# Performance work log

Hardware: AMD Instinct MI355X
Metric: run time of the kernel (lower is better)

Reference implementation:

```python
"""Hybrid decoder block with parallel head groups (Hymba-style integration).

One layer: x -> x + W_out[ SSD_group(n) || ShortConv_group(n) ],  n = RMSNorm(x)
           h -> h + SwiGLU(RMSNorm(h)); output = RMSNorm_final(h).
Both head groups read the same normalised input through ONE combined input
projection whose columns are partitioned among the groups; their outputs are
concatenated over head groups and mixed by ONE output projection.

Inputs:  x (BATCH, SEQ, D_MODEL) float32, plus per-layer weights stacked over DEPTH.
Output:  (BATCH, SEQ, D_MODEL).
"""
import jax, jax.numpy as jnp
from jax import lax
import numpy as np

D_MODEL = 2048
BATCH = 4
SEQ = 4096
DEPTH = 1

D_SSM = D_MODEL
SSM_HEADDIM = 64
SSM_HEADS = D_SSM // SSM_HEADDIM
SSM_GROUPS = 8
SSM_STATE = 128
SSM_CONV = 4
CHUNK = 128
DT_MIN = 1e-3
DT_MAX = 1e-1
D_CONV = D_MODEL
SHORT_CONV = 3
D_MIX = D_SSM + D_CONV
D_FF = -(-(8 * D_MODEL) // (3 * 256)) * 256
EPS = 1e-5

D_XBC = D_SSM + 2 * SSM_GROUPS * SSM_STATE
OFF_Z = 0
OFF_XBC = OFF_Z + D_SSM
OFF_DT = OFF_XBC + D_XBC
OFF_CB = OFF_DT + SSM_HEADS
OFF_CC = OFF_CB + D_CONV
OFF_CX = OFF_CC + D_CONV
D_IN = OFF_CX + D_CONV


def _rmsnorm(x, g):
    xf = x.astype(jnp.float32)
    y = xf * lax.rsqrt(jnp.mean(xf * xf, axis=-1, keepdims=True) + EPS)
    return (y * g.astype(jnp.float32)).astype(x.dtype)


def _causal_dwconv(u, w):
    """Depthwise causal conv over positions. u (B,S,C), w (K,C): y_t = sum_k w[k] u_{t-K+1+k}."""
    K = w.shape[0]
    S = u.shape[1]
    up = jnp.pad(u, ((0, 0), (K - 1, 0), (0, 0)))
    y = up[:, K - 1:K - 1 + S] * w[K - 1]
    for k in range(K - 1):
        y = y + up[:, k:k + S] * w[k]
    return y


def _ssd_chunked(xh, dt, A, Bm, Cm):
    """Mamba-2 SSD: h_t = exp(dt_t A) h_{t-1} + dt_t x_t B_t^T,  y_t = C_t h_t.
    xh (b,S,H,P), dt (b,S,H) f32, A (H,) f32, Bm/Cm (b,S,G,N). Returns (b,S,H,P) f32."""
    b, S, H, P = xh.shape
    G, N = Bm.shape[2], Bm.shape[3]
    R = H // G
    nc = S // CHUNK
    f32 = jnp.float32
    X = (xh.astype(f32) * dt[..., None]).reshape(b, nc, CHUNK, G, R, P)
    dA = jnp.moveaxis((dt * A).reshape(b, nc, CHUNK, G, R), 2, -1)
    Bc = Bm.astype(f32).reshape(b, nc, CHUNK, G, N)
    Cc = Cm.astype(f32).reshape(b, nc, CHUNK, G, N)
    dA_cs = jnp.cumsum(dA, axis=-1)
    causal = jnp.tril(jnp.ones((CHUNK, CHUNK), dtype=bool))
    seg = dA_cs[..., :, None] - dA_cs[..., None, :]
    L = jnp.exp(jnp.where(causal, seg, -jnp.inf))
    CB = jnp.einsum('bclgn,bcsgn->bcgls', Cc, Bc)
    M = CB[:, :, :, None] * L
    y_diag = jnp.einsum('bcgrls,bcsgrp->bclgrp', M, X)
    decay_states = jnp.exp(dA_cs[..., -1:] - dA_cs)
    states = jnp.einsum('bclgn,bcgrl,bclgrp->bcgrpn', Bc, decay_states, X)
    chunk_decay = jnp.exp(dA_cs[..., -1])

    def step(h, inp):
        dec, st = inp
        return h * dec[..., None, None] + st, h

    h0 = jnp.zeros((b, G, R, P, N), f32)
    _, prev = lax.scan(step, h0, (jnp.moveaxis(chunk_decay, 1, 0), jnp.moveaxis(states, 1, 0)))
    prev = jnp.moveaxis(prev, 0, 1)
    y_off = jnp.einsum('bclgn,bcgrpn,bcgrl->bclgrp', Cc, prev, jnp.exp(dA_cs))
    return (y_diag + y_off).reshape(b, S, H, P)


def _ssd_group(z, xbc, dt_raw, conv_w, conv_b, dt_bias, A_log, Dskip, norm_g):
    b, S, _ = z.shape
    xbc = jax.nn.silu(_causal_dwconv(xbc, conv_w) + conv_b)
    xs = xbc[..., :D_SSM].reshape(b, S, SSM_HEADS, SSM_HEADDIM)
    Bm = xbc[..., D_SSM:D_SSM + SSM_GROUPS * SSM_STATE].reshape(b, S, SSM_GROUPS, SSM_STATE)
    Cm = xbc[..., D_SSM + SSM_GROUPS * SSM_STATE:].reshape(b, S, SSM_GROUPS, SSM_STATE)
    dt = jax.nn.softplus(dt_raw.astype(jnp.float32) + dt_bias.astype(jnp.float32))
    A = -jnp.exp(A_log.astype(jnp.float32))
    y = _ssd_chunked(xs, dt, A, Bm, Cm)
    y = y + Dskip.astype(jnp.float32)[:, None] * xs.astype(jnp.float32)
    y = y.reshape(b, S, D_SSM).astype(z.dtype)
    return _rmsnorm(y * jax.nn.silu(z), norm_g)


def _shortconv_group(gb, gc, u, conv_w):
    return gb * _causal_dwconv(gc * u, conv_w)


def setup_inputs(seed: int = 0) -> dict:
    key = jax.random.key(seed)
    ks = jax.random.split(key, 16)
    f32 = jnp.float32
    nrm = lambda k, shape, s: jax.random.normal(k, shape, f32) * s
    x = jax.random.normal(ks[0], (BATCH, SEQ, D_MODEL), f32)
    norm_mix_g = 1.0 + nrm(ks[1], (DEPTH, D_MODEL), 0.02)
    w_in = nrm(ks[2], (DEPTH, D_MODEL, D_IN), D_MODEL ** -0.5)
    ssm_conv_w = nrm(ks[3], (DEPTH, SSM_CONV, D_XBC), SSM_CONV ** -0.5)
    ssm_conv_b = nrm(ks[4], (DEPTH, D_XBC), 0.02)
    dt0 = jnp.exp(jax.random.uniform(ks[5], (DEPTH, SSM_HEADS), f32)
                  * (np.log(DT_MAX) - np.log(DT_MIN)) + np.log(DT_MIN))
    ssm_dt_bias = dt0 + jnp.log(-jnp.expm1(-dt0))
    ssm_A_log = jnp.log(jax.random.uniform(ks[6], (DEPTH, SSM_HEADS), f32, 1.0, 16.0))
    ssm_D = 1.0 + nrm(ks[7], (DEPTH, SSM_HEADS), 0.1)
    ssm_norm_g = 1.0 + nrm(ks[8], (DEPTH, D_SSM), 0.02)
    sc_conv_w = nrm(ks[9], (DEPTH, SHORT_CONV, D_CONV), SHORT_CONV ** -0.5)
    w_out = nrm(ks[10], (DEPTH, D_MIX, D_MODEL), D_MIX ** -0.5)
    norm_ffn_g = 1.0 + nrm(ks[11], (DEPTH, D_MODEL), 0.02)
    w_gate = nrm(ks[12], (DEPTH, D_MODEL, D_FF), D_MODEL ** -0.5)
    w_up = nrm(ks[13], (DEPTH, D_MODEL, D_FF), D_MODEL ** -0.5)
    w_down = nrm(ks[14], (DEPTH, D_FF, D_MODEL), D_FF ** -0.5)
    norm_final_g = 1.0 + nrm(ks[15], (D_MODEL,), 0.02)
    return {"x": x, "norm_mix_g": norm_mix_g, "w_in": w_in, "ssm_conv_w": ssm_conv_w,
            "ssm_conv_b": ssm_conv_b, "ssm_dt_bias": ssm_dt_bias, "ssm_A_log": ssm_A_log,
            "ssm_D": ssm_D, "ssm_norm_g": ssm_norm_g, "sc_conv_w": sc_conv_w, "w_out": w_out,
            "norm_ffn_g": norm_ffn_g, "w_gate": w_gate, "w_up": w_up, "w_down": w_down,
            "norm_final_g": norm_final_g}


def reference(x, norm_mix_g, w_in, ssm_conv_w, ssm_conv_b, ssm_dt_bias, ssm_A_log, ssm_D,
              ssm_norm_g, sc_conv_w, w_out, norm_ffn_g, w_gate, w_up, w_down, norm_final_g):
    h = x
    for l in range(DEPTH):
        n = _rmsnorm(h, norm_mix_g[l])
        proj = jnp.einsum('bsd,de->bse', n, w_in[l])
        y_ssm = _ssd_group(proj[..., OFF_Z:OFF_XBC], proj[..., OFF_XBC:OFF_DT],
                           proj[..., OFF_DT:OFF_CB], ssm_conv_w[l], ssm_conv_b[l],
                           ssm_dt_bias[l], ssm_A_log[l], ssm_D[l], ssm_norm_g[l])
        y_sc = _shortconv_group(proj[..., OFF_CB:OFF_CC], proj[..., OFF_CC:OFF_CX],
                                proj[..., OFF_CX:D_IN], sc_conv_w[l])
        y_mix = jnp.concatenate([y_ssm, y_sc], axis=-1)
        h = h + jnp.einsum('bse,ed->bsd', y_mix, w_out[l])
        n2 = _rmsnorm(h, norm_ffn_g[l])
        g = jnp.einsum('bsd,df->bsf', n2, w_gate[l])
        u = jnp.einsum('bsd,df->bsf', n2, w_up[l])
        h = h + jnp.einsum('bsf,fd->bsd', jax.nn.silu(g) * u, w_down[l])
    return _rmsnorm(h, norm_final_g)
```

## Files before the change

kernel.hip:

```cpp
#include <hip/hip_runtime.h>
#include <hip/hip_cooperative_groups.h>
#include <cstdio>
namespace cg = cooperative_groups;

#define LAS __attribute__((address_space(3)))
typedef unsigned short bf16_t;
typedef short bf16x8 __attribute__((ext_vector_type(8)));
typedef float f32x4 __attribute__((ext_vector_type(4)));
typedef unsigned u32x4 __attribute__((ext_vector_type(4)));
typedef unsigned u32x2 __attribute__((ext_vector_type(2)));

constexpr int M_ = 16384, D_ = 2048, DIN = 12320, NPROJ = 12288, DFF = 5632, DMIX = 4096, NGU = 11264;
constexpr int SEQ = 4096;
constexpr float EPS = 1e-5f;
constexpr int LDS_BYTES = 159744;
#ifndef PROBE_PHASE
#define PROBE_PHASE -1
#endif
#define NREP(k) ((PROBE_PHASE == (k)) ? 1 + (p.ph_hi < 100) : 1)
constexpr int TAB_OFF = 131072;

constexpr size_t WS_PROJ = 0;
constexpr size_t WS_R = (size_t)M_ * NPROJ * 2;
constexpr size_t WS_XN = WS_R;
constexpr size_t WS_BTIN = WS_R + (size_t)M_ * D_ * 2;
constexpr size_t WS_YMIX = WS_R;
constexpr size_t WS_H1F = 0;
constexpr size_t WS_H1B = (size_t)M_ * D_ * 4;
constexpr size_t WS_HFF = WS_H1B + (size_t)M_ * D_ * 2;
constexpr size_t WS_SSQ3 = WS_HFF + (size_t)M_ * DFF * 2;
constexpr size_t WS_NEED = WS_R + (size_t)M_ * DMIX * 2;
constexpr size_t DO_BTOUT = 0;
constexpr size_t DO_BTGU = (size_t)D_ * DMIX * 2;
constexpr size_t DO_BTDN = DO_BTGU + (size_t)NGU * D_ * 2;
constexpr size_t DO_DT = DO_BTDN + (size_t)D_ * DFF * 2;
constexpr size_t DO_SSQ1 = DO_DT + (size_t)M_ * 32 * 4;
constexpr size_t DO_SSQ2 = DO_SSQ1 + (size_t)M_ * 32 * 4;
static_assert(DO_SSQ2 + (size_t)M_ * 32 * 4 <= (size_t)M_ * D_ * 4, "d_out scratch");
static_assert(WS_SSQ3 + (size_t)M_ * 32 * 4 <= WS_R, "ws overlay");

struct Params {
    const float* x; const float* norm_mix_g; const float* w_in; const float* ssm_conv_w; const float* ssm_conv_b;
    const float* ssm_dt_bias; const float* ssm_A_log; const float* ssm_D; const float* ssm_norm_g; const float* sc_conv_w;
    const float* w_out; const float* norm_ffn_g; const float* w_gate; const float* w_up; const float* w_down; const float* norm_final_g;
    float* out; unsigned char* ws; int ph_lo, ph_hi;
};

typedef float f32x2_t __attribute__((ext_vector_type(2)));
typedef __bf16 bf16x2_t __attribute__((ext_vector_type(2)));
__device__ __forceinline__ unsigned cvt_pk_bf16(float lo, float hi) { const f32x2_t v = {lo, hi}; return __builtin_bit_cast(unsigned, __builtin_convertvector(v, bf16x2_t)); }
__device__ __forceinline__ float bflo(unsigned u) { return __uint_as_float(u << 16); }
__device__ __forceinline__ float bfhi(unsigned u) { return __uint_as_float(u & 0xffff0000u); }
__device__ __forceinline__ int lane_id() { int l; asm volatile("v_mbcnt_lo_u32_b32 %0, -1, 0\n\tv_mbcnt_hi_u32_b32 %0, -1, %0" : "=v"(l)); return l; }
__device__ __forceinline__ float silu_f(float v) { return v * __builtin_amdgcn_rcpf(1.0f + __expf(-v)); }

__device__ __forceinline__ size_t ssq_idx(int row, int part) { return ((size_t)(row >> 5) * 32 + part) * 32 + (row & 31); }

namespace pg8 {
constexpr int BM = 256, BK = 64, HALF = 128, HTB = HALF * BK * 2, STAGE_BYTES = 8 * HTB, NXCD = 8, WGM = 8;
__device__ __forceinline__ int lds_byte(int r, int c) { const int st = (r >> 4) * 2 + (c >> 5), rr = r & 15, cc = c & 31, ob = rr * 64 + cc * 2; return st * 1024 + (ob ^ (((ob >> 9) & 1) << 5)); }
__device__ __forceinline__ void stage_rc(int b, int& R, int& C) { const int st = b / 1024, sb = b % 1024, swz = sb ^ (((sb >> 9) & 1) << 5); R = (st >> 1) * 16 + swz / 64; C = (st & 1) * 32 + (swz % 64) / 2; }
__device__ __forceinline__ int perm32(int rho) { const int n = rho >> 4, i = rho & 15; return 8 * (i >> 2) + 4 * n + (i & 3); }
struct Unit { int pm, pn; };
struct Gemm { const bf16_t* A; const bf16_t* Bt; int M, N, K; };
struct StaticOrder {
    int nM, nN, nwg, G, c;
    __device__ void init(int M, int N, int G_, int c_) { nM = M / BM; nN = N / BM; nwg = nM * nN; G = G_; c = c_; }
    __device__ bool next(int i, Unit& u) const {
        const long L = (long)i * G + c; if (L >= nwg) return false;
        int wgid = (int)L; { const int q = nwg / NXCD, r = nwg % NXCD, xcd = wgid % NXCD, off = wgid / NXCD; wgid = (xcd < r ? xcd * (q + 1) : r * (q + 1) + (xcd - r) * q) + off; }
        const int nig = WGM * nN, gid = wgid / nig, fm = gid * WGM, gsz = (nM - fm) < WGM ? (nM - fm) : WGM;
        u.pm = fm + ((wgid % nig) % gsz); u.pn = (wgid % nig) / gsz; return true;
    }
};
template <class Epi>
__device__ __forceinline__ void gemm_phase(LAS unsigned char* lds, const Gemm g, const StaticOrder& S, const Epi& E, int wv) {
    const int wid = wv, lane = lane_id(), tid = wid * 64 + lane, wr = wid >> 2, wc = wid & 3, fr = lane & 15, fq = lane >> 4;
    const int K = g.K, nt = K / BK;
    unsigned voffA[2], voffB[2];
#pragma unroll
    for (int i = 0; i < 2; ++i) { int R, C; stage_rc(tid * 16 + i * 8192, R, C); const int Rb = (R & ~31) + perm32(R & 31);
        voffA[i] = (unsigned)(R * K + C) * 2u; voffB[i] = (unsigned)(Rb * K + C) * 2u; }
    const size_t kstep = (size_t)(BK * 2);
    const size_t hstep = (size_t)HALF * K * 2;
    const size_t tstep = 2 * hstep;
    const unsigned ldsw = (unsigned)wid * 1024u;
    const int aoff = lds_byte(wr * 64 + fr, fq * 8), boff = lds_byte(wc * 32 + fr, fq * 8);
#define PG8_SA(b, h) (((b) * 2 + (h)) * HTB)
#define PG8_SB(b, h) ((4 + (b) * 2 + (h)) * HTB)
#define PG8_STAGE(bufoff, gbase, voff) do { _Pragma("unroll") for (int _i = 0; _i < 2; ++_i) \
        __builtin_amdgcn_global_load_lds((const unsigned*)((const char*)(gbase) + (voff)[_i]), (LAS unsigned*)(lds + (bufoff) + ldsw + _i * 8192), 16, 0, 0); } while (0)
#define PG8_LDA(dst, b, h) do { _Pragma("unroll") for (int m = 0; m < 4; ++m) _Pragma("unroll") for (int k = 0; k < 2; ++k) dst[m][k] = *(const LAS bf16x8*)(lds + PG8_SA(b, h) + aoff + m * 2048 + k * 1024); } while (0)
#define PG8_LDB(dst, b, h) do { _Pragma("unroll") for (int n = 0; n < 2; ++n) _Pragma("unroll") for (int k = 0; k < 2; ++k) dst[n][k] = *(const LAS bf16x8*)(lds + PG8_SB(b, h) + boff + n * 2048 + k * 1024); } while (0)
#define PG8_MMA(ai, bj, At, Bt) do { __builtin_amdgcn_s_setprio(1); _Pragma("unroll") for (int m = 0; m < 4; ++m) _Pragma("unroll") for (int n = 0; n < 2; ++n) _Pragma("unroll") for (int k = 0; k < 2; ++k) \
        acc[ai][bj][m][n] = __builtin_amdgcn_mfma_f32_16x16x32_bf16(Bt[n][k], At[m][k], acc[ai][bj][m][n], 0, 0, 0); __builtin_amdgcn_s_setprio(0); } while (0)
#define PG8_WAIT_V(n) asm volatile("s_waitcnt vmcnt(" #n ")" ::: "memory")
#define PG8_WAIT_L(n) asm volatile("s_waitcnt lgkmcnt(" #n ")" ::: "memory")
#define PG8_BAR __builtin_amdgcn_s_barrier()
#define PG8_SCHED __builtin_amdgcn_sched_barrier(0)
    Unit cur, nxt; int ui = 0;
    if (!S.next(0, cur)) return;
    f32x4 acc[2][2][4][2];
#pragma unroll
    for (int a = 0; a < 2; ++a)
#pragma unroll
        for (int b = 0; b < 2; ++b)
#pragma unroll
            for (int m = 0; m < 4; ++m)
#pragma unroll
                for (int n = 0; n < 2; ++n) acc[a][b][m][n] = (f32x4){0.f, 0.f, 0.f, 0.f};
    bf16x8 At[4][2], B0[2][2], B1[2][2];
    const char* cA = (const char*)g.A + (size_t)cur.pm * tstep; const char* cB = (const char*)g.Bt + (size_t)cur.pn * tstep;
    if constexpr (Epi::HAS_TAB) {
        Unit uu; for (int i = 0; i < 28 && S.next(i, uu); ++i) E.prep(uu, (LAS float*)(lds + TAB_OFF + i * 1024), tid);
    }
    PG8_STAGE(PG8_SB(0, 0), cB, voffB); PG8_STAGE(PG8_SB(0, 1), cB + hstep, voffB); PG8_STAGE(PG8_SA(0, 0), cA, voffA); PG8_STAGE(PG8_SA(0, 1), cA + hstep, voffA);
    if (wr == 1) PG8_BAR;
    PG8_WAIT_V(2); PG8_BAR;
    PG8_STAGE(PG8_SB(1, 0), cB + kstep, voffB); PG8_STAGE(PG8_SA(1, 0), cA + kstep, voffA); PG8_STAGE(PG8_SB(1, 1), cB + hstep + kstep, voffB);
    PG8_WAIT_V(6); PG8_BAR;
    for (;;) {
        const bool has_next = S.next(ui + 1, nxt);
        const char* nA = has_next ? (const char*)g.A + (size_t)nxt.pm * tstep : cA; const char* nB = has_next ? (const char*)g.Bt + (size_t)nxt.pn * tstep : cB;
        LAS const float* tabc = (LAS const float*)(lds + TAB_OFF + ui * 1024);
        for (int t = 0; t < nt; t += 2) {
            const bool last = (t == nt - 2);
            const char* a1 = cA + (size_t)(t + 1) * kstep;
            const char* a2 = last ? nA : cA + (size_t)(t + 2) * kstep; const char* b2 = last ? nB : cB + (size_t)(t + 2) * kstep;
            const char* a3 = a2 + kstep; const char* b3 = b2 + kstep;
            if constexpr (Epi::MID_T >= 0) { if (t == Epi::MID_T) {
#pragma unroll
                for (int ai = 0; ai < 2; ++ai)
#pragma unroll
                    for (int m = 0; m < 4; ++m) { const float s = tabc[ai * HALF + wr * 64 + m * 16 + fr];
#pragma unroll
                        for (int bj = 0; bj < 2; ++bj)
#pragma unroll
                            for (int n = 0; n < 2; ++n) acc[ai][bj][m][n] *= s; } } }
            PG8_LDB(B0, 0, 0); PG8_LDB(B1, 0, 1); PG8_SCHED; PG8_LDA(At, 0, 0); PG8_STAGE(PG8_SA(1, 1), a1 + hstep, voffA);
            PG8_WAIT_V(8); PG8_WAIT_L(0); PG8_BAR; PG8_MMA(0, 0, At, B0); PG8_MMA(0, 1, At, B1); PG8_BAR; PG8_SCHED;
            PG8_LDA(At, 0, 1); PG8_STAGE(PG8_SB(0, 0), b2, voffB); PG8_STAGE(PG8_SB(0, 1), b2 + hstep, voffB); PG8_STAGE(PG8_SA(0, 0), a2, voffA);
            PG8_WAIT_V(8); PG8_WAIT_L(0); PG8_BAR; PG8_MMA(1, 0, At, B0); PG8_MMA(1, 1, At, B1); PG8_BAR; PG8_SCHED;
            PG8_LDB(B0, 1, 0); PG8_LDB(B1, 1, 1); PG8_SCHED; PG8_LDA(At, 1, 0); PG8_STAGE(PG8_SA(0, 1), a2 + hstep, voffA);
            PG8_WAIT_V(8); PG8_WAIT_L(0); PG8_BAR; PG8_MMA(0, 0, At, B0); PG8_MMA(0, 1, At, B1); PG8_BAR; PG8_SCHED;
            PG8_LDA(At, 1, 1); PG8_STAGE(PG8_SB(1, 0), b3, voffB); PG8_STAGE(PG8_SB(1, 1), b3 + hstep, voffB); PG8_STAGE(PG8_SA(1, 0), a3, voffA);
            PG8_WAIT_V(8); PG8_WAIT_L(0); PG8_BAR; PG8_MMA(1, 0, At, B0); PG8_MMA(1, 1, At, B1); PG8_BAR; PG8_SCHED;
        }
        if (wr == 0) PG8_BAR;
        E(acc, cur, tabc, wr, wc, fr, fq);
        if (!has_next) break;
#pragma unroll
        for (int a = 0; a < 2; ++a)
#pragma unroll
            for (int b = 0; b < 2; ++b)
#pragma unroll
                for (int m = 0; m < 4; ++m)
#pragma unroll
                    for (int n = 0; n < 2; ++n) acc[a][b][m][n] = (f32x4){0.f, 0.f, 0.f, 0.f};
        cur = nxt; cA = nA; cB = nB; ++ui;
        if (wr == 1) PG8_BAR;
    }
    PG8_WAIT_V(0);
    PG8_BAR;
#undef PG8_SA
#undef PG8_SB
#undef PG8_STAGE
#undef PG8_LDA
#undef PG8_LDB
#undef PG8_MMA
#undef PG8_WAIT_V
#undef PG8_WAIT_L
#undef PG8_BAR
#undef PG8_SCHED
}
}

__device__ __forceinline__ void rstd_table(const float* ssq, int row0, LAS float* tab, int t) {
    const int r = t >> 1, hf = t & 1;
    const float* p = ssq + ssq_idx(row0 + r, hf * 16);
    float s = 0.f;
#pragma unroll
    for (int i = 0; i < 16; ++i) s += p[i * 32];
    s += __shfl_xor(s, 1);
    if (!hf) tab[r] = rsqrtf(s * (1.0f / 2048.0f) + EPS);
}

struct EpiProj {
    static constexpr bool HAS_TAB = false; static constexpr int MID_T = -1;
    bf16_t* O;
    __device__ __forceinline__ void prep(const pg8::Unit&, LAS float*, int) const {}
    __device__ __forceinline__ void operator()(const f32x4 (&acc)[2][2][4][2], const pg8::Unit& u, LAS const float*, int wr, int wc, int fr, int fq) const {
        const int row0 = u.pm * 256 + wr * 64 + fr, col0 = u.pn * 256 + wc * 32 + 8 * fq;
#pragma unroll
        for (int ai = 0; ai < 2; ++ai)
#pragma unroll
            for (int m = 0; m < 4; ++m) { bf16_t* rowp = O + (size_t)(row0 + ai * 128 + m * 16) * NPROJ + col0;
#pragma unroll
// ... 95 lines not shown
#pragma unroll
        for (int i = 0; i < 8; ++i) { v[i] = xr[lane + 64 * i]; ss += (v[i][0] * v[i][0] + v[i][1] * v[i][1]) + (v[i][2] * v[i][2] + v[i][3] * v[i][3]); }
#pragma unroll
        for (int o = 32; o >= 1; o >>= 1) ss += __shfl_xor(ss, o);
        const float rstd = rsqrtf(ss * (1.0f / 2048.0f) + EPS);
#pragma unroll
        for (int i = 0; i < 8; ++i) { const f32x4 g4 = ((const f32x4*)p.norm_mix_g)[lane + 64 * i];
            u32x2 w; w.x = cvt_pk_bf16(v[i][0] * rstd * g4[0], v[i][1] * rstd * g4[1]); w.y = cvt_pk_bf16(v[i][2] * rstd * g4[2], v[i][3] * rstd * g4[3]);
            *(u32x2*)(xn + (size_t)row * D_ + 4 * (lane + 64 * i)) = w; }
    }
    constexpr int U_IN = 16 * 193;
    for (int u = blockIdx.x; u < U_IN; u += G) {
        const int kt = u & 15, jt = u >> 4, j0 = jt * 64; const int jvalid = (jt == 192) ? 32 : 64;
        const int c0 = j0 < 6144 ? j0 : (j0 < 12288 ? j0 + 32 : 6144);
        p0_tile(t, p.w_in, DIN, kt * 128, c0, jvalid, bt_in, D_, j0, nullptr, 0, tid);
    }
}
__device__ void wconv_units(const Params& p, LAS unsigned char* lds, int first, int stride, int wv) {
    const int tid = wv * 64 + lane_id();
    LAS float* t = (LAS float*)lds;
    bf16_t* bt_out = (bf16_t*)((unsigned char*)p.out + DO_BTOUT);
    bf16_t* bt_gu = (bf16_t*)((unsigned char*)p.out + DO_BTGU);
    bf16_t* bt_dn = (bf16_t*)((unsigned char*)p.out + DO_BTDN);
    constexpr int U_OUT = 32 * 32, U_GU = 16 * 176, U_DN = 44 * 32;
    for (int u = first; u < U_OUT + U_GU + U_DN; u += stride) {
        if (u < U_OUT) { const int v = u, kt = v & 31, jt = v >> 5;
            p0_tile(t, p.w_out, D_, kt * 128, jt * 64, 64, bt_out, DMIX, jt * 64, p.ssm_norm_g, 2048, tid); }
        else if (u < U_OUT + U_GU) { const int v = u - U_OUT, kt = v & 15, jt = v >> 4, j0 = jt * 64, pn = j0 >> 8, r0 = j0 & 255;
            p0_tile(t, r0 < 128 ? p.w_gate : p.w_up, DFF, kt * 128, 128 * pn + (r0 & 127), 64, bt_gu, D_, j0, p.norm_ffn_g, 2048, tid); }
        else { const int v = u - U_OUT - U_GU, kt = v % 44, jt = v / 44;
            p0_tile(t, p.w_down, D_, kt * 128, jt * 64, 64, bt_dn, DFF, jt * 64, nullptr, 0, tid); }
    }
}

__device__ void dt_units(const Params& p, LAS unsigned char* lds, int wv) {
    const int lane = lane_id(), w = wv, tid = wv * 64 + lane, fr = lane & 15, fq = lane >> 4;
    const bf16_t* xn = (const bf16_t*)(p.ws + WS_XN);
    const bf16_t* bt = (const bf16_t*)(p.ws + WS_BTIN) + (size_t)NPROJ * D_;
    float* dt = (float*)((unsigned char*)p.out + DO_DT);
    LAS float* red = (LAS float*)lds;
    for (int rb = blockIdx.x; rb < M_ / 64; rb += gridDim.x) {
        const int row0 = rb * 64;
        f32x4 acc[4][2];
#pragma unroll
        for (int m = 0; m < 4; ++m)
#pragma unroll
            for (int n = 0; n < 2; ++n) acc[m][n] = (f32x4){0.f, 0.f, 0.f, 0.f};
#pragma unroll 2
        for (int ks = 0; ks < 8; ++ks) {
            const int kb = w * 256 + ks * 32 + fq * 8;
            bf16x8 a[4], b[2];
#pragma unroll
            for (int m = 0; m < 4; ++m) a[m] = *(const bf16x8*)(xn + (size_t)(row0 + 16 * m + fr) * D_ + kb);
#pragma unroll
            for (int n = 0; n < 2; ++n) b[n] = *(const bf16x8*)(bt + (size_t)(16 * n + fr) * D_ + kb);
#pragma unroll
            for (int m = 0; m < 4; ++m)
#pragma unroll
                for (int n = 0; n < 2; ++n) acc[m][n] = __builtin_amdgcn_mfma_f32_16x16x32_bf16(a[m], b[n], acc[m][n], 0, 0, 0);
        }
#pragma unroll
        for (int m = 0; m < 4; ++m)
#pragma unroll
            for (int n = 0; n < 2; ++n)
#pragma unroll
                for (int j = 0; j < 4; ++j) red[w * 2048 + (16 * m + 4 * fq + j) * 32 + 16 * n + fr] = acc[m][n][j];
        __syncthreads();
        {
            const int idx = tid * 4, r = idx >> 5, c = idx & 31;
            f32x4 s = (f32x4){0.f, 0.f, 0.f, 0.f};
#pragma unroll
            for (int ww = 0; ww < 8; ++ww) s += *(LAS const f32x4*)(red + ww * 2048 + idx);
            const f32x4 bias = *(const f32x4*)(p.ssm_dt_bias + c);
            f32x4 o;
#pragma unroll
            for (int j = 0; j < 4; ++j) { const float v = s[j] + bias[j]; o[j] = v > 20.f ? v : log1pf(expf(v)); }
            *(f32x4*)(dt + (size_t)(row0 + r) * 32 + c) = o;
        }
        __syncthreads();
    }
}

__device__ void bc_conv_phase(const Params& p, LAS unsigned char* lds, int wv) {
    const int tid = wv * 64 + lane_id(), cv = tid & 3, run = tid >> 2;
    bf16_t* proj = (bf16_t*)(p.ws + WS_PROJ);
    LAS u32x4* stash = (LAS u32x4*)lds;
    for (int sq = blockIdx.x; sq < 4 * 64; sq += gridDim.x) {
        const int b = sq >> 6, slab = sq & 63;
        const int xcol = 2048 + slab * 32 + cv * 8;
        float wk[4][8], bs[8];
#pragma unroll
        for (int k = 0; k < 4; ++k) { const f32x4 a = *(const f32x4*)(p.ssm_conv_w + k * 4096 + xcol), c = *(const f32x4*)(p.ssm_conv_w + k * 4096 + xcol + 4);
#pragma unroll
            for (int j = 0; j < 4; ++j) { wk[k][j] = a[j]; wk[k][4 + j] = c[j]; } }
        { const f32x4 a = *(const f32x4*)(p.ssm_conv_b + xcol), c = *(const f32x4*)(p.ssm_conv_b + xcol + 4);
#pragma unroll
          for (int j = 0; j < 4; ++j) { bs[j] = a[j]; bs[4 + j] = c[j]; } }
        __syncthreads();
#pragma unroll 1
        for (int tile = 0; tile < 8; ++tile) {
            bf16_t* base = proj + (size_t)(b * SEQ + tile * 512 + run * 4) * NPROJ + 2048 + xcol;
            u32x4 raw[7];
#pragma unroll
            for (int r = 0; r < 7; ++r) {
                const int row = run * 4 + r - 3;
                if (row >= 0) raw[r] = *(const u32x4*)(base + (long)(r - 3) * NPROJ);
                else raw[r] = (tile == 0) ? (u32x4){0u, 0u, 0u, 0u} : stash[(row + 3) * 4 + cv];
            }
            u32x4 ov[4];
#pragma unroll
            for (int j = 0; j < 4; ++j) {
                float o[8];
#pragma unroll
                for (int q = 0; q < 4; ++q) {
                    const unsigned x0 = raw[j][q], x1 = raw[j + 1][q], x2 = raw[j + 2][q], x3 = raw[j + 3][q];
                    o[2 * q] = silu_f(bs[2 * q] + wk[0][2 * q] * bflo(x0) + wk[1][2 * q] * bflo(x1) + wk[2][2 * q] * bflo(x2) + wk[3][2 * q] * bflo(x3));
                    o[2 * q + 1] = silu_f(bs[2 * q + 1] + wk[0][2 * q + 1] * bfhi(x0) + wk[1][2 * q + 1] * bfhi(x1) + wk[2][2 * q + 1] * bfhi(x2) + wk[3][2 * q + 1] * bfhi(x3));
                }
                ov[j].x = cvt_pk_bf16(o[0], o[1]); ov[j].y = cvt_pk_bf16(o[2], o[3]); ov[j].z = cvt_pk_bf16(o[4], o[5]); ov[j].w = cvt_pk_bf16(o[6], o[7]);
            }
            asm volatile("s_waitcnt vmcnt(0) lgkmcnt(0)" ::: "memory");
            __syncthreads();
            if (run == 127) { stash[0 * 4 + cv] = raw[4]; stash[1 * 4 + cv] = raw[5]; stash[2 * 4 + cv] = raw[6]; }
#pragma unroll
            for (int j = 0; j < 4; ++j) *(u32x4*)(base + (long)j * NPROJ) = ov[j];
            __syncthreads();
        }
    }
}

constexpr int SROW = 272;
constexpr int L_CM = 0, L_BM = 34816, L_BDT = 69632, L_XT = 104448, L_HB = 121856  , L_CS = 156672, L_DT = 157184, L_CW = 157696  ;
__device__ __forceinline__ int swz_off(int row, int kblk) { return row * SROW + ((kblk ^ ((row >> 3) & 7)) << 4); }
__device__ __forceinline__ void ssd_load(u32x4 (&raw)[5], const bf16_t* base, bool first, int l0) {
#pragma unroll
    for (int r = 0; r < 5; ++r) raw[r] = (first && (l0 + r - 3) < 0) ? (u32x4){0u, 0u, 0u, 0u} : *(const u32x4*)(base + (long)(r - 3) * NPROJ);
}
template <int GI>
__device__ __forceinline__ void ssd_conv(LAS unsigned char* lds, const u32x4 (&raw)[5], int cv, int l0, float sa, float sb) {
    LAS const f32x4* cw = (LAS const f32x4*)(lds + L_CW) + cv * 10;
    float o0[8], o1[8];
#pragma unroll
    for (int hq = 0; hq < 2; ++hq) {
        const f32x4 w0 = cw[0 + hq], w1 = cw[2 + hq], w2 = cw[4 + hq], w3 = cw[6 + hq], bs = cw[8 + hq];
#pragma unroll
        for (int e2 = 0; e2 < 2; ++e2) {
            const int q = hq * 2 + e2;
            const unsigned x0 = raw[0][q], x1 = raw[1][q], x2 = raw[2][q], x3 = raw[3][q], x4 = raw[4][q];
            const int ea = e2 * 2, eb = e2 * 2 + 1;
            const float va = bs[ea] + w0[ea] * bflo(x0) + w1[ea] * bflo(x1) + w2[ea] * bflo(x2) + w3[ea] * bflo(x3);
            const float vb = bs[eb] + w0[eb] * bfhi(x0) + w1[eb] * bfhi(x1) + w2[eb] * bfhi(x2) + w3[eb] * bfhi(x3);
            const float ua = bs[ea] + w0[ea] * bflo(x1) + w1[ea] * bflo(x2) + w2[ea] * bflo(x3) + w3[ea] * bflo(x4);
            const float ub = bs[eb] + w0[eb] * bfhi(x1) + w1[eb] * bfhi(x2) + w2[eb] * bfhi(x3) + w3[eb] * bfhi(x4);
            o0[2 * q] = silu_f(va); o0[2 * q + 1] = silu_f(vb); o1[2 * q] = silu_f(ua); o1[2 * q + 1] = silu_f(ub);
        }
    }
    if (GI == 0) {
#pragma unroll
        for (int e = 0; e < 8; ++e) { const int prow = cv * 8 + e;
            *(LAS unsigned*)(lds + L_XT + swz_off(prow, l0 >> 3) + (l0 & 7) * 2) = cvt_pk_bf16(o0[e] * sa, o1[e] * sb); }
    } else {
        u32x4 w0; w0.x = cvt_pk_bf16(o0[0], o0[1]); w0.y = cvt_pk_bf16(o0[2], o0[3]); w0.z = cvt_pk_bf16(o0[4], o0[5]); w0.w = cvt_pk_bf16(o0[6], o0[7]);
        u32x4 w1; w1.x = cvt_pk_bf16(o1[0], o1[1]); w1.y = cvt_pk_bf16(o1[2], o1[3]); w1.z = cvt_pk_bf16(o1[4], o1[5]); w1.w = cvt_pk_bf16(o1[6], o1[7]);
        const int nb = ((GI - 1) & 1) * 64 + cv * 8;
        if (GI < 3) {
            *(LAS u32x4*)(lds + L_BM + l0 * SROW + nb * 2) = w0; *(LAS u32x4*)(lds + L_BM + (l0 + 1) * SROW + nb * 2) = w1;
#pragma unroll
            for (int e = 0; e < 8; ++e) { const int nrow = nb + e;
                *(LAS unsigned*)(lds + L_BDT + swz_off(nrow, l0 >> 3) + (l0 & 7) * 2) = cvt_pk_bf16(o0[e] * sa, o1[e] * sb); }
        } else {
            *(LAS u32x4*)(lds + L_CM + l0 * SROW + nb * 2) = w0; *(LAS u32x4*)(lds + L_CM + (l0 + 1) * SROW + nb * 2) = w1;
        }
    }
}
template <int GI>
__device__ __forceinline__ void ssd_put(LAS unsigned char* lds, const u32x4 (&rw)[2], int cv, int l0, float sa, float sb) {
    const int nb = ((GI - 1) & 1) * 64 + cv * 8;
    if (GI < 3) {
        *(LAS u32x4*)(lds + L_BM + l0 * SROW + nb * 2) = rw[0]; *(LAS u32x4*)(lds + L_BM + (l0 + 1) * SROW + nb * 2) = rw[1];
#pragma unroll
        for (int q = 0; q < 4; ++q) {
            *(LAS unsigned*)(lds + L_BDT + swz_off(nb + 2 * q, l0 >> 3) + (l0 & 7) * 2) = cvt_pk_bf16(bflo(rw[0][q]) * sa, bflo(rw[1][q]) * sb);
            *(LAS unsigned*)(lds + L_BDT + swz_off(nb + 2 * q + 1, l0 >> 3) + (l0 & 7) * 2) = cvt_pk_bf16(bfhi(rw[0][q]) * sa, bfhi(rw[1][q]) * sb);
        }
    } else {
        *(LAS u32x4*)(lds + L_CM + l0 * SROW + nb * 2) = rw[0]; *(LAS u32x4*)(lds + L_CM + (l0 + 1) * SROW + nb * 2) = rw[1];
    }
}
__device__ void ssd_unit(const Params& p, LAS unsigned char* lds, int b, int h, int wv) {
    const int lane = lane_id(), w = wv, tid = wv * 64 + lane, fr = lane & 15, fq = lane >> 4;
    const int g = h >> 2;
    const bf16_t* proj = (const bf16_t*)(p.ws + WS_PROJ);
    const float* dtg = (const float*)((const unsigned char*)p.out + DO_DT);
    bf16_t* ymix = (bf16_t*)(p.ws + WS_YMIX);
    float* ssq1 = (float*)((unsigned char*)p.out + DO_SSQ1);
    LAS float* CSv = (LAS float*)(lds + L_CS);
    LAS float* DTv = (LAS float*)(lds + L_DT);
    LAS float* CW = (LAS float*)(lds + L_CW);
    const float Aneg = -__expf(p.ssm_A_log[h]);
    const float Dh = p.ssm_D[h];
    for (int idx = tid; idx < 320; idx += 512) {
        const int e = idx & 7, k = (idx >> 3) % 5, cvi = idx / 40;
        const int xcol = h * 64 + cvi * 8 + e;
        CW[idx] = (k < 4) ? p.ssm_conv_w[k * 4096 + xcol] : p.ssm_conv_b[xcol];
    }
    for (int idx = tid; idx < 64 * 17; idx += 512) *(LAS u32x4*)(lds + L_HB + idx * 16) = (u32x4){0u, 0u, 0u, 0u};
    f32x4 Hacc[4];
#pragma unroll
// ... 84 lines not shown
            if (ks < nks2) { const bf16x8 mf = *(LAS const bf16x8*)(lds + L_CM + lrow * SROW + (32 * ks + 8 * fq) * 2);
#pragma unroll
                for (int pt = 0; pt < 4; ++pt) y[pt] = __builtin_amdgcn_mfma_f32_16x16x32_bf16(xf[pt], mf, y[pt], 0, 0, 0); }
            const bf16x8 bdf = *(LAS const bf16x8*)(lds + L_BDT + swz_off(16 * w + fr, 4 * ks + fq));
#pragma unroll
            for (int pt = 0; pt < 4; ++pt) Hacc[pt] = __builtin_amdgcn_mfma_f32_16x16x32_bf16(bdf, xf[pt], Hacc[pt], 0, 0, 0);
        }
#pragma unroll
        for (int pt = 0; pt < 4; ++pt) { u32x2 wv2; wv2.x = cvt_pk_bf16(Hacc[pt][0], Hacc[pt][1]); wv2.y = cvt_pk_bf16(Hacc[pt][2], Hacc[pt][3]);
            *(LAS u32x2*)(lds + hb_nxt + (16 * pt + fr) * SROW + (16 * w + 4 * fq) * 2) = wv2; }
        { float ss = 0.f; const size_t orow = (size_t)(row0 + lrow);
#pragma unroll
          for (int pt = 0; pt < 4; ++pt) {
            const float z0 = bflo(zr[pt].x), z1 = bfhi(zr[pt].x), z2 = bflo(zr[pt].y), z3 = bfhi(zr[pt].y);
            const float v0 = y[pt][0] * silu_f(z0), v1 = y[pt][1] * silu_f(z1), v2 = y[pt][2] * silu_f(z2), v3 = y[pt][3] * silu_f(z3);
            ss += (v0 * v0 + v1 * v1) + (v2 * v2 + v3 * v3);
            u32x2 wv; wv.x = cvt_pk_bf16(v0, v1); wv.y = cvt_pk_bf16(v2, v3);
            *(u32x2*)(ymix + orow * DMIX + h * 64 + 16 * pt + 4 * fq) = wv; }
          ss += __shfl_xor(ss, 16); ss += __shfl_xor(ss, 32);
          if (fq == 0) ssq1[ssq_idx((int)orow, h)] = ss; }
        __syncthreads();
    }
}
__device__ void sc_unit(const Params& p, int unit, int wv) {
    const int tid = wv * 64 + lane_id(), cvx = tid & 255, th = tid >> 8;
    const bf16_t* proj = (const bf16_t*)(p.ws + WS_PROJ);
    bf16_t* ymix = (bf16_t*)(p.ws + WS_YMIX);
    const int t0 = unit * 64 + th * 32, c0 = cvx * 8;
    float w0[8], w1[8], w2[8];
    { const f32x4* a = (const f32x4*)(p.sc_conv_w + c0); const f32x4* bq = (const f32x4*)(p.sc_conv_w + 2048 + c0); const f32x4* cq = (const f32x4*)(p.sc_conv_w + 4096 + c0);
#pragma unroll
      for (int q = 0; q < 2; ++q) { const f32x4 x0 = a[q], x1 = bq[q], x2 = cq[q];
#pragma unroll
        for (int j = 0; j < 4; ++j) { w0[q * 4 + j] = x0[j]; w1[q * 4 + j] = x1[j]; w2[q * 4 + j] = x2[j]; } } }
    float pm1[8], pm2[8];
#pragma unroll
    for (int e = 0; e < 8; ++e) { pm1[e] = 0.f; pm2[e] = 0.f; }
    if ((t0 & (SEQ - 1)) != 0) {
        const bf16_t* r2 = proj + (size_t)(t0 - 2) * NPROJ, * r1 = proj + (size_t)(t0 - 1) * NPROJ;
        const u32x4 c2 = *(const u32x4*)(r2 + 8192 + c0), x2 = *(const u32x4*)(r2 + 10240 + c0), c1 = *(const u32x4*)(r1 + 8192 + c0), x1 = *(const u32x4*)(r1 + 10240 + c0);
#pragma unroll
        for (int q = 0; q < 4; ++q) { pm2[2 * q] = bflo(c2[q]) * bflo(x2[q]); pm2[2 * q + 1] = bfhi(c2[q]) * bfhi(x2[q]); pm1[2 * q] = bflo(c1[q]) * bflo(x1[q]); pm1[2 * q + 1] = bfhi(c1[q]) * bfhi(x1[q]); }
    }
#pragma unroll 4
    for (int i = 0; i < 32; ++i) {
        const bf16_t* r = proj + (size_t)(t0 + i) * NPROJ;
        const u32x4 gb = *(const u32x4*)(r + 6144 + c0), gc = *(const u32x4*)(r + 8192 + c0), gx = *(const u32x4*)(r + 10240 + c0);
        float o[8];
#pragma unroll
        for (int q = 0; q < 4; ++q) {
            const float pa = bflo(gc[q]) * bflo(gx[q]), pb = bfhi(gc[q]) * bfhi(gx[q]);
            o[2 * q] = bflo(gb[q]) * (w0[2 * q] * pm2[2 * q] + w1[2 * q] * pm1[2 * q] + w2[2 * q] * pa);
            o[2 * q + 1] = bfhi(gb[q]) * (w0[2 * q + 1] * pm2[2 * q + 1] + w1[2 * q + 1] * pm1[2 * q + 1] + w2[2 * q + 1] * pb);
            pm2[2 * q] = pm1[2 * q]; pm2[2 * q + 1] = pm1[2 * q + 1]; pm1[2 * q] = pa; pm1[2 * q + 1] = pb;
        }
        u32x4 wv; wv.x = cvt_pk_bf16(o[0], o[1]); wv.y = cvt_pk_bf16(o[2], o[3]); wv.z = cvt_pk_bf16(o[4], o[5]); wv.w = cvt_pk_bf16(o[6], o[7]);
        *(u32x4*)(ymix + (size_t)(t0 + i) * DMIX + 2048 + c0) = wv;
    }
}
__device__ void phase2(const Params& p, LAS unsigned char* lds, int wv) {
    const int G = gridDim.x, bid = blockIdx.x;
    const bool split = G >= 256;
    if (!split || bid < 128) { for (int u = bid; u < 128; u += (split ? 128 : G)) ssd_unit(p, lds, u >> 5, u & 31, wv); }
    if (!split || bid >= 128) { for (int u = (split ? bid - 128 : bid); u < M_ / 64; u += (split ? G - 128 : G)) sc_unit(p, u, wv); }
    if (!split || bid >= 128) wconv_units(p, lds, split ? bid - 128 : bid, split ? G - 128 : G, wv);
}

__device__ void phase6(const Params& p, int wv) {
    const int lane = lane_id(), wave = wv;
    const float* h2 = (const float*)(p.ws + WS_H1F);
    const float* ssq3 = (const float*)(p.ws + WS_SSQ3);
    for (int row = blockIdx.x * 8 + wave; row < M_; row += gridDim.x * 8) {
        float s = (lane < 32) ? ssq3[ssq_idx(row, lane)] : 0.f;
#pragma unroll
        for (int o = 32; o >= 1; o >>= 1) s += __shfl_xor(s, o);
        const float rstd = rsqrtf(s * (1.0f / 2048.0f) + EPS);
        const f32x4* hr = (const f32x4*)(h2 + (size_t)row * D_);
        f32x4* orow = (f32x4*)(p.out + (size_t)row * D_);
#pragma unroll
        for (int i = 0; i < 8; ++i) { const f32x4 v = hr[lane + 64 * i], g4 = ((const f32x4*)p.norm_final_g)[lane + 64 * i]; orow[lane + 64 * i] = v * rstd * g4; }
    }
}

__global__ void __launch_bounds__(512) hymba_fwd(Params p) {
    extern __shared__ __attribute__((aligned(16))) unsigned char shm[];
    LAS unsigned char* lds = (LAS unsigned char*)shm;
    cg::grid_group grid = cg::this_grid();
    const int lo = p.ph_lo, hi = p.ph_hi;
    const int wv = __builtin_amdgcn_readfirstlane(threadIdx.x >> 6);
#ifdef DBG_CLEAR
    for (int i = threadIdx.x; i < LDS_BYTES / 16; i += 512) *(LAS u32x4*)(lds + i * 16) = (u32x4){0u, 0u, 0u, 0u};
    __syncthreads();
#endif
#define IN(k) (lo <= (k) && (k) < hi)
#define SEAM(k) do { if (IN(k) && IN((k) + 1)) { \
        asm volatile("s_waitcnt vmcnt(0) lgkmcnt(0)" ::: "memory"); __syncthreads();                 \
        if (wv == 0) { __builtin_amdgcn_fence(__ATOMIC_RELEASE, "agent"); asm volatile("s_waitcnt vmcnt(0)" ::: "memory"); }     \
        grid.sync(); \
        if (wv == 0) { __builtin_amdgcn_fence(__ATOMIC_ACQUIRE, "agent"); asm volatile("s_waitcnt vmcnt(0)" ::: "memory"); }     \
        __syncthreads(); } } while (0)
    if (IN(0)) for (int rep = 0; rep < NREP(0); ++rep) phase0(p, lds, wv);
    SEAM(0);
    if (IN(1)) for (int rep = 0; rep < NREP(1); ++rep) {
        pg8::Gemm g{(const bf16_t*)(p.ws + WS_XN), (const bf16_t*)(p.ws + WS_BTIN), M_, NPROJ, D_}; pg8::StaticOrder S; S.init(M_, NPROJ, gridDim.x, blockIdx.x);
        EpiProj E{(bf16_t*)(p.ws + WS_PROJ)};
        pg8::gemm_phase<EpiProj>(lds, g, S, E, wv);
        dt_units(p, lds, wv);
    }
    SEAM(1);
    if (IN(2)) bc_conv_phase(p, lds, wv);
    SEAM(2);
    if (IN(3)) for (int rep = 0; rep < NREP(3); ++rep) phase2(p, lds, wv);
    SEAM(3);
    if (IN(4)) for (int rep = 0; rep < NREP(4); ++rep) {
        pg8::Gemm g{(const bf16_t*)(p.ws + WS_YMIX), (const bf16_t*)((unsigned char*)p.out + DO_BTOUT), M_, D_, DMIX}; pg8::StaticOrder S; S.init(M_, D_, gridDim.x, blockIdx.x);
        EpiOut E{p.x, (float*)(p.ws + WS_H1F), (bf16_t*)(p.ws + WS_H1B), (const float*)((unsigned char*)p.out + DO_SSQ1), (float*)((unsigned char*)p.out + DO_SSQ2)};
        pg8::gemm_phase<EpiOut>(lds, g, S, E, wv);
    }
    SEAM(4);
    if (IN(5)) for (int rep = 0; rep < NREP(5); ++rep) {
        pg8::Gemm g{(const bf16_t*)(p.ws + WS_H1B), (const bf16_t*)((unsigned char*)p.out + DO_BTGU), M_, NGU, D_}; pg8::StaticOrder S; S.init(M_, NGU, gridDim.x, blockIdx.x);
        EpiGU E{(const float*)((unsigned char*)p.out + DO_SSQ2), (bf16_t*)(p.ws + WS_HFF)};
        pg8::gemm_phase<EpiGU>(lds, g, S, E, wv);
    }
    SEAM(5);
    if (IN(6)) {
        pg8::Gemm g{(const bf16_t*)(p.ws + WS_HFF), (const bf16_t*)((unsigned char*)p.out + DO_BTDN), M_, D_, DFF}; pg8::StaticOrder S; S.init(M_, D_, gridDim.x, blockIdx.x);
        EpiDown E{(float*)(p.ws + WS_H1F), (float*)(p.ws + WS_SSQ3)};
        pg8::gemm_phase<EpiDown>(lds, g, S, E, wv);
    }
    SEAM(6);
    if (IN(7)) for (int rep = 0; rep < NREP(7); ++rep) phase6(p, wv);
#undef IN
#undef SEAM
}

extern "C" void kernel_launch(void* const* d_in, const int* in_sizes, int n_in, void* d_out, int out_size, void* d_ws, size_t ws_size, hipStream_t stream) {
    static int grid = 0;
    if (grid == 0) {
        if (n_in != 16 || out_size != M_ * D_ || ws_size < WS_NEED) { fprintf(stderr, "kernel_launch: unexpected shapes (n_in %d out %d ws %zu, need %zu)\n", n_in, out_size, ws_size, (size_t)WS_NEED); grid = -1; return; }
        int dev = 0, cus = 0, per_cu = 0;
        (void)hipGetDevice(&dev);
        (void)hipDeviceGetAttribute(&cus, hipDeviceAttributeMultiprocessorCount, dev);
        if (hipFuncSetAttribute((const void*)hymba_fwd, hipFuncAttributeMaxDynamicSharedMemorySize, LDS_BYTES) != hipSuccess) { fprintf(stderr, "kernel_launch: hipFuncSetAttribute failed\n"); grid = -1; return; }
        if (hipOccupancyMaxActiveBlocksPerMultiprocessor(&per_cu, (const void*)hymba_fwd, 512, LDS_BYTES) != hipSuccess || per_cu < 1) { fprintf(stderr, "kernel_launch: occupancy query failed (%d)\n", per_cu); (void)hipGetLastError(); per_cu = 1; }
        grid = cus * per_cu;
    }
    if (grid < 0) return;
    Params p{};
    p.x = (const float*)d_in[0]; p.norm_mix_g = (const float*)d_in[1]; p.w_in = (const float*)d_in[2]; p.ssm_conv_w = (const float*)d_in[3]; p.ssm_conv_b = (const float*)d_in[4];
    p.ssm_dt_bias = (const float*)d_in[5]; p.ssm_A_log = (const float*)d_in[6]; p.ssm_D = (const float*)d_in[7]; p.ssm_norm_g = (const float*)d_in[8]; p.sc_conv_w = (const float*)d_in[9];
    p.w_out = (const float*)d_in[10]; p.norm_ffn_g = (const float*)d_in[11]; p.w_gate = (const float*)d_in[12]; p.w_up = (const float*)d_in[13]; p.w_down = (const float*)d_in[14]; p.norm_final_g = (const float*)d_in[15];
    p.out = (float*)d_out; p.ws = (unsigned char*)d_ws;
#ifdef DBG_MEMSET
    (void)hipMemsetAsync(d_ws, 0, WS_NEED, stream); (void)hipMemsetAsync(d_out, 0, (size_t)out_size * 4, stream);
#endif
#ifndef N_CUTS
#define N_CUTS 1
#endif
    for (int li = 0; li < N_CUTS; ++li) {
        p.ph_lo = (N_CUTS == 8) ? li : 0; p.ph_hi = (N_CUTS == 8) ? li + 1 : 8;
        void* args[] = {&p};
        hipError_t e = hipLaunchCooperativeKernel((const void*)hymba_fwd, dim3(grid), dim3(512), args, LDS_BYTES, stream);
        if (e != hipSuccess) fprintf(stderr, "kernel_launch: cooperative launch failed: %s (grid %d)\n", hipGetErrorString(e), grid);
    }
}
```

Before: 2.487 ms.

## Replace grid.sync with hierarchical per-XCD atomic barrier and widen BC conv tiles

Swaps the cooperative-groups grid sync between phases for a custom two-level barrier. Blocks first count in per XCD, then one leader per XCD counts in at a global counter, which cuts cross-die atomic contention. The barrier state lives in a slice of the output scratch that is cleared with a memset before each launch. The BC conv phase is also reshaped so each work item covers 64 columns and each thread handles 8 rows, halving the slab count and amortising the 3-row halo over more rows. The table prep loop shrinks to 27 entries, likely to free the LDS bytes the barrier state now uses, and the spin loops carry a timeout escape that risks silent desync.

```diff
diff --git a/kernel.hip b/kernel.hip
--- a/kernel.hip
+++ b/kernel.hip
@@ -36,7 +36,8 @@
 constexpr size_t DO_DT = DO_BTDN + (size_t)D_ * DFF * 2;
 constexpr size_t DO_SSQ1 = DO_DT + (size_t)M_ * 32 * 4;
 constexpr size_t DO_SSQ2 = DO_SSQ1 + (size_t)M_ * 32 * 4;
-static_assert(DO_SSQ2 + (size_t)M_ * 32 * 4 <= (size_t)M_ * D_ * 4, "d_out scratch");
+constexpr size_t DO_XBAR = DO_SSQ2 + (size_t)M_ * 32 * 4;
+static_assert(DO_XBAR + 16384 <= (size_t)M_ * D_ * 4, "d_out scratch");
 static_assert(WS_SSQ3 + (size_t)M_ * 32 * 4 <= WS_R, "ws overlay");
 
 struct Params {
@@ -112,7 +113,7 @@
     bf16x8 At[4][2], B0[2][2], B1[2][2];
     const char* cA = (const char*)g.A + (size_t)cur.pm * tstep; const char* cB = (const char*)g.Bt + (size_t)cur.pn * tstep;
     if constexpr (Epi::HAS_TAB) {
-        Unit uu; for (int i = 0; i < 28 && S.next(i, uu); ++i) E.prep(uu, (LAS float*)(lds + TAB_OFF + i * 1024), tid);
+        Unit uu; for (int i = 0; i < 27 && S.next(i, uu); ++i) E.prep(uu, (LAS float*)(lds + TAB_OFF + i * 1024), tid);
     }
     PG8_STAGE(PG8_SB(0, 0), cB, voffB); PG8_STAGE(PG8_SB(0, 1), cB + hstep, voffB); PG8_STAGE(PG8_SA(0, 0), cA, voffA); PG8_STAGE(PG8_SA(0, 1), cA + hstep, voffA);
     if (wr == 1) PG8_BAR;
@@ -374,12 +375,12 @@
 }
 
 __device__ void bc_conv_phase(const Params& p, LAS unsigned char* lds, int wv) {
-    const int tid = wv * 64 + lane_id(), cv = tid & 3, run = tid >> 2;
+    const int tid = wv * 64 + lane_id(), cv = tid & 7, run = tid >> 3;
     bf16_t* proj = (bf16_t*)(p.ws + WS_PROJ);
     LAS u32x4* stash = (LAS u32x4*)lds;
-    for (int sq = blockIdx.x; sq < 4 * 64; sq += gridDim.x) {
-        const int b = sq >> 6, slab = sq & 63;
-        const int xcol = 2048 + slab * 32 + cv * 8;
+    for (int sq = blockIdx.x; sq < 4 * 32; sq += gridDim.x) {
+        const int b = sq >> 5, slab = sq & 31;
+        const int xcol = 2048 + slab * 64 + cv * 8;
         float wk[4][8], bs[8];
 #pragma unroll
         for (int k = 0; k < 4; ++k) { const f32x4 a = *(const f32x4*)(p.ssm_conv_w + k * 4096 + xcol), c = *(const f32x4*)(p.ssm_conv_w + k * 4096 + xcol + 4);
@@ -391,17 +392,17 @@
         __syncthreads();
 #pragma unroll 1
         for (int tile = 0; tile < 8; ++tile) {
-            bf16_t* base = proj + (size_t)(b * SEQ + tile * 512 + run * 4) * NPROJ + 2048 + xcol;
-            u32x4 raw[7];
-#pragma unroll
-            for (int r = 0; r < 7; ++r) {
-                const int row = run * 4 + r - 3;
+            bf16_t* base = proj + (size_t)(b * SEQ + tile * 512 + run * 8) * NPROJ + 2048 + xcol;
+            u32x4 raw[11];
+#pragma unroll
+            for (int r = 0; r < 11; ++r) {
+                const int row = run * 8 + r - 3;
                 if (row >= 0) raw[r] = *(const u32x4*)(base + (long)(r - 3) * NPROJ);
-                else raw[r] = (tile == 0) ? (u32x4){0u, 0u, 0u, 0u} : stash[(row + 3) * 4 + cv];
+                else raw[r] = (tile == 0) ? (u32x4){0u, 0u, 0u, 0u} : stash[(row + 3) * 8 + cv];
             }
-            u32x4 ov[4];
-#pragma unroll
-            for (int j = 0; j < 4; ++j) {
+            u32x4 ov[8];
+#pragma unroll
+            for (int j = 0; j < 8; ++j) {
                 float o[8];
 #pragma unroll
                 for (int q = 0; q < 4; ++q) {
@@ -413,9 +414,9 @@
             }
             asm volatile("s_waitcnt vmcnt(0) lgkmcnt(0)" ::: "memory");
             __syncthreads();
-            if (run == 127) { stash[0 * 4 + cv] = raw[4]; stash[1 * 4 + cv] = raw[5]; stash[2 * 4 + cv] = raw[6]; }
-#pragma unroll
-            for (int j = 0; j < 4; ++j) *(u32x4*)(base + (long)j * NPROJ) = ov[j];
+            if (run == 63) { stash[0 * 8 + cv] = raw[8]; stash[1 * 8 + cv] = raw[9]; stash[2 * 8 + cv] = raw[10]; }
+#pragma unroll
+            for (int j = 0; j < 8; ++j) *(u32x4*)(base + (long)j * NPROJ) = ov[j];
             __syncthreads();
         }
     }
@@ -666,6 +667,63 @@
     }
 }
 
+
+#define XB_TMO      128
+#define XB_XCNT(j)  (256  + 64 * (j))
+#define XB_XSUB(j)  (1280 + 64 * (j))
+#define XB_XGEN(j)  (2304 + 64 * (j))
+#define XB_TOP      3328
+#define XB_TOPGEN   3392
+#define XCD_BAR_WORDS 3456
+#define XB_SPIN_CAP (1u << 18)
+__device__ __forceinline__ unsigned xb_ld(unsigned* p)              { return __hip_atomic_load(p, __ATOMIC_RELAXED, __HIP_MEMORY_SCOPE_AGENT); }
+__device__ __forceinline__ unsigned xb_add(unsigned* p, unsigned v) { return __hip_atomic_fetch_add(p, v, __ATOMIC_RELAXED, __HIP_MEMORY_SCOPE_AGENT); }
+__device__ __forceinline__ unsigned xb_xcc_id() { return (unsigned)__builtin_amdgcn_s_getreg((3 << 11) | 20) & 0xFu; }
+#define XB_SPIN(cond, bar) do { unsigned _sp = 0; while (cond) { __builtin_amdgcn_s_sleep(1); \
+    if ((++_sp & 255u) == 0u) { if (xb_ld(&(bar)[XB_TMO])) break; if (_sp > XB_SPIN_CAP) { atomicAdd(&(bar)[XB_TMO], 1u); break; } } } } while (0)
+struct XcdBarrier { unsigned* bar; unsigned x; volatile LAS unsigned* st; };
+__device__ __forceinline__ void xcd_barrier_complete(unsigned* bar, unsigned x, unsigned& nloc, unsigned& nx) {
+    const unsigned G = gridDim.x * gridDim.y * gridDim.z;
+    unsigned sum, cnt, mine, sp = 0u;
+    for (;;) {
+        sum = 0u; cnt = 0u; mine = 0u;
+#pragma unroll
+        for (unsigned j = 0; j < 16; ++j) { const unsigned c = xb_ld(&bar[XB_XCNT(j)]); sum += c; cnt += (c > 0u) ? 1u : 0u; mine = (j == x) ? c : mine; }
+        if (sum == G) break;
+        __builtin_amdgcn_s_sleep(1);
+        if ((++sp & 255u) == 0u) { if (xb_ld(&bar[XB_TMO])) break; if (sp > XB_SPIN_CAP) { atomicAdd(&bar[XB_TMO], 1u); break; } }
+    }
+    nloc = mine > 0u ? mine : 1u; nx = cnt > 0u ? cnt : 1u;
+}
+__device__ __forceinline__ void xcd_barrier(const XcdBarrier& b, bool leader) {
+    asm volatile("s_waitcnt vmcnt(0)" ::: "memory");
+    __syncthreads();
+    if (leader) {
+        unsigned* bar = b.bar;
+        __builtin_amdgcn_s_waitcnt(0);
+        unsigned nloc = b.st[0], nx = b.st[1];
+        if (nloc == 0u) { xcd_barrier_complete(bar, b.x, nloc, nx); b.st[0] = nloc; b.st[1] = nx; }
+        const unsigned old = xb_add(&bar[XB_XSUB(b.x)], 1u);
+        const unsigned gen = old / nloc;
+        if (old + 1u == (gen + 1u) * nloc) {
+            __builtin_amdgcn_fence(__ATOMIC_RELEASE, "agent");
+            asm volatile("s_waitcnt vmcnt(0)" ::: "memory");
+            const unsigned og = xb_add(&bar[XB_TOP], 1u);
+            const unsigned tg = og / nx;
+            if (og + 1u == (tg + 1u) * nx) xb_add(&bar[XB_TOPGEN], 1u);
+            else XB_SPIN(xb_ld(&bar[XB_TOPGEN]) == tg, bar);
+            __builtin_amdgcn_fence(__ATOMIC_ACQUIRE, "agent");
+            xb_add(&bar[XB_XGEN(b.x)], 1u);
+            asm volatile("s_waitcnt vmcnt(0)" ::: "memory");
+        } else {
+            XB_SPIN(xb_ld(&bar[XB_XGEN(b.x)]) == gen, bar);
+            __builtin_amdgcn_fence(__ATOMIC_ACQUIRE, "agent");
+            asm volatile("s_waitcnt vmcnt(0)" ::: "memory");
+        }
+    }
+    __syncthreads();
+}
+
 __global__ void __launch_bounds__(512) hymba_fwd(Params p) {
     extern __shared__ __attribute__((aligned(16))) unsigned char shm[];
     LAS unsigned char* lds = (LAS unsigned char*)shm;
@@ -683,31 +741,38 @@
         grid.sync(); \
         if (wv == 0) { __builtin_amdgcn_fence(__ATOMIC_ACQUIRE, "agent"); asm volatile("s_waitcnt vmcnt(0)" ::: "memory"); }     \
         __syncthreads(); } } while (0)
+    volatile LAS unsigned* xst = (volatile LAS unsigned*)(lds + LDS_BYTES - 16);
+    const bool xlead = (wv == 0) && (lane_id() == 0);
+    if (xlead) { xst[0] = 0u; xst[1] = 0u; }
+    __syncthreads();
+    XcdBarrier xb; xb.bar = (unsigned*)((unsigned char*)p.out + DO_XBAR); xb.x = xb_xcc_id(); xb.st = xst;
+    if (xlead) (void)xb_add(&xb.bar[XB_XCNT(xb.x)], 1u);
+#define XSEAM(k) do { if (IN(k) && IN((k) + 1)) xcd_barrier(xb, (wv == 0) && (lane_id() == 0)); } while (0)
     if (IN(0)) for (int rep = 0; rep < NREP(0); ++rep) phase0(p, lds, wv);
-    SEAM(0);
+    XSEAM(0);
     if (IN(1)) for (int rep = 0; rep < NREP(1); ++rep) {
         pg8::Gemm g{(const bf16_t*)(p.ws + WS_XN), (const bf16_t*)(p.ws + WS_BTIN), M_, NPROJ, D_}; pg8::StaticOrder S; S.init(M_, NPROJ, gridDim.x, blockIdx.x);
         EpiProj E{(bf16_t*)(p.ws + WS_PROJ)};
         pg8::gemm_phase<EpiProj>(lds, g, S, E, wv);
         dt_units(p, lds, wv);
     }
-    SEAM(1);
+    XSEAM(1);
     if (IN(2)) bc_conv_phase(p, lds, wv);
-    SEAM(2);
+    XSEAM(2);
     if (IN(3)) for (int rep = 0; rep < NREP(3); ++rep) phase2(p, lds, wv);
-    SEAM(3);
+    XSEAM(3);
     if (IN(4)) for (int rep = 0; rep < NREP(4); ++rep) {
         pg8::Gemm g{(const bf16_t*)(p.ws + WS_YMIX), (const bf16_t*)((unsigned char*)p.out + DO_BTOUT), M_, D_, DMIX}; pg8::StaticOrder S; S.init(M_, D_, gridDim.x, blockIdx.x);
         EpiOut E{p.x, (float*)(p.ws + WS_H1F), (bf16_t*)(p.ws + WS_H1B), (const float*)((unsigned char*)p.out + DO_SSQ1), (float*)((unsigned char*)p.out + DO_SSQ2)};
         pg8::gemm_phase<EpiOut>(lds, g, S, E, wv);
     }
-    SEAM(4);
+    XSEAM(4);
     if (IN(5)) for (int rep = 0; rep < NREP(5); ++rep) {
         pg8::Gemm g{(const bf16_t*)(p.ws + WS_H1B), (const bf16_t*)((unsigned char*)p.out + DO_BTGU), M_, NGU, D_}; pg8::StaticOrder S; S.init(M_, NGU, gridDim.x, blockIdx.x);
         EpiGU E{(const float*)((unsigned char*)p.out + DO_SSQ2), (bf16_t*)(p.ws + WS_HFF)};
         pg8::gemm_phase<EpiGU>(lds, g, S, E, wv);
     }
-    SEAM(5);
+    XSEAM(5);
     if (IN(6)) {
         pg8::Gemm g{(const bf16_t*)(p.ws + WS_HFF), (const bf16_t*)((unsigned char*)p.out + DO_BTDN), M_, D_, DFF}; pg8::StaticOrder S; S.init(M_, D_, gridDim.x, blockIdx.x);
         EpiDown E{(float*)(p.ws + WS_H1F), (float*)(p.ws + WS_SSQ3)};
@@ -744,7 +809,8 @@
 #endif
     for (int li = 0; li < N_CUTS; ++li) {
         p.ph_lo = (N_CUTS == 8) ? li : 0; p.ph_hi = (N_CUTS == 8) ? li + 1 : 8;
-        void* args[] = {&p};
+        (void)hipMemsetAsync((unsigned char*)d_out + DO_XBAR, 0, XCD_BAR_WORDS * sizeof(unsigned), stream);
+    void* args[] = {&p};
         hipError_t e = hipLaunchCooperativeKernel((const void*)hymba_fwd, dim3(grid), dim3(512), args, LDS_BYTES, stream);
         if (e != hipSuccess) fprintf(stderr, "kernel_launch: cooperative launch failed: %s (grid %d)\n", hipGetErrorString(e), grid);
     }
```

After: 2.312 ms. 7.0% less time.
